# Performance work log

Hardware: AMD Instinct MI355X
Metric: run time of the kernel (lower is better)

Reference implementation:

```python
"""One layer of a conditioned hybrid bidirectional encoder trunk with parallel head groups, applied to two request groups that share the same weights.

Layer (Conformer macaron with adaLN conditioning):
  x += 1/2 * g1 * SwiGLU_1(mod(rmsnorm(x), sh1, sc1))
  x += g2 * W_out[ SWA-GQA-with-sink heads || MLA heads ](mod(rmsnorm(x), sh2, sc2))
  x += 1/2 * g3 * SwiGLU_2(mod(rmsnorm(x), sh3, sc3))
  x  = rmsnorm(x)
where (sh*, sc*, g*) = Linear(silu(c)) per sequence.

Inputs:  x_prompt (BATCH, SEQ, D_MODEL), x_sample (DEC_BATCH, DEC_SEQ, D_MODEL),
         c_prompt (BATCH, D_MODEL), c_sample (DEC_BATCH, D_MODEL), weights stacked over DEPTH.
Outputs: (y_prompt (BATCH, SEQ, D_MODEL), y_sample (DEC_BATCH, DEC_SEQ, D_MODEL)).
"""
import math
import jax, jax.numpy as jnp
from jax import lax
import numpy as np

D_MODEL = 1024
BATCH = 4
SEQ = 8192
DEPTH = 1
DEC_BATCH = 8
DEC_SEQ = 4096

D_FF = 2816
N_HEADS_A = 8
N_KV_A = 2
HEAD_DIM_A = 64
GROUP_A = N_HEADS_A // N_KV_A
WINDOW = 128
BLOCK = 128
N_HEADS_B = 8
Q_LORA = 256
KV_LORA = 128
NOPE_B = 64
ROPE_B = 32
QK_DIM_B = NOPE_B + ROPE_B
V_DIM_B = 64
ROPE_THETA = 10000.0
EPS = 1e-6
A_Q = N_HEADS_A * HEAD_DIM_A
A_KV = N_KV_A * HEAD_DIM_A
IN_WIDTH = A_Q + 2 * A_KV + Q_LORA + KV_LORA + ROPE_B
MIX_WIDTH = N_HEADS_A * HEAD_DIM_A + N_HEADS_B * V_DIM_B
N_MOD = 9


def rmsnorm(x, g):
    xf = x.astype(jnp.float32)
    y = xf * lax.rsqrt(jnp.mean(xf * xf, axis=-1, keepdims=True) + EPS)
    return (y * g.astype(jnp.float32)).astype(x.dtype)


def modulate(h, shift, scale):
    return h * (1 + scale[:, None, :]) + shift[:, None, :]


def rope(x):
    S, d = x.shape[1], x.shape[-1]
    pos = jnp.arange(S, dtype=jnp.float32)
    inv = ROPE_THETA ** (-jnp.arange(0, d, 2, dtype=jnp.float32) / d)
    ang = pos[:, None] * inv[None, :]
    cos = jnp.cos(ang)[None, :, None, :]
    sin = jnp.sin(ang)[None, :, None, :]
    xf = x.astype(jnp.float32)
    x1, x2 = xf[..., : d // 2], xf[..., d // 2:]
    out = jnp.concatenate([x1 * cos - x2 * sin, x2 * cos + x1 * sin], axis=-1)
    return out.astype(x.dtype)


def swiglu(h, wg, wu, wd):
    return (jax.nn.silu(h @ wg) * (h @ wu)) @ wd


def window_attention(q, k, v, sink):
    B, S, H, d = q.shape
    nb = S // BLOCK
    qb = q.reshape(B, nb, BLOCK, N_KV_A, GROUP_A, d)
    pad = ((0, 0), (BLOCK, BLOCK), (0, 0), (0, 0))
    kp = jnp.pad(k, pad).reshape(B, nb + 2, BLOCK, N_KV_A, d)
    vp = jnp.pad(v, pad).reshape(B, nb + 2, BLOCK, N_KV_A, d)
    kw = jnp.concatenate([kp[:, :-2], kp[:, 1:-1], kp[:, 2:]], axis=2)
    vw = jnp.concatenate([vp[:, :-2], vp[:, 1:-1], vp[:, 2:]], axis=2)
    s = jnp.einsum('bnqhgd,bnjhd->bnhgqj', qb, kw).astype(jnp.float32) / math.sqrt(d)
    qi = jnp.arange(BLOCK)[:, None]
    kj = jnp.arange(3 * BLOCK)[None, :]
    band = jnp.abs(kj - BLOCK - qi) <= WINDOW
    kpos = jnp.arange(nb)[:, None] * BLOCK + jnp.arange(3 * BLOCK)[None, :] - BLOCK
    inside = (kpos >= 0) & (kpos < S)
    mask = band[None, :, :] & inside[:, None, :]
    s = jnp.where(mask[None, :, None, None, :, :], s, -1e30)
    sk = sink.astype(jnp.float32).reshape(N_KV_A, GROUP_A)[None, None, :, :, None, None]
    m = jnp.maximum(jnp.max(s, axis=-1, keepdims=True), sk)
    p = jnp.exp(s - m)
    p = p / (jnp.sum(p, axis=-1, keepdims=True) + jnp.exp(sk - m))
    o = jnp.einsum('bnhgqj,bnjhd->bnqhgd', p.astype(v.dtype), vw)
    return o.reshape(B, S, H * d)


def dense_attention(q, k, v):
    B, S, H, dq = q.shape
    nb = S // BLOCK
    qb = q.reshape(B, nb, BLOCK, H, dq).transpose(1, 0, 2, 3, 4)
    scale = 1.0 / math.sqrt(dq)

    def one(qblk):
        s = jnp.einsum('bqhd,bkhd->bhqk', qblk, k).astype(jnp.float32) * scale
        p = jax.nn.softmax(s, axis=-1)
        return jnp.einsum('bhqk,bkhd->bqhd', p.astype(v.dtype), v)

    o = lax.map(one, qb)
    return o.transpose(1, 0, 2, 3, 4).reshape(B, S, H * v.shape[-1])


def token_mixing(h, w_in, swa_q_norm, swa_k_norm, swa_sink, mla_q_lora_norm, mla_w_uq,
                 mla_kv_lora_norm, mla_w_ukv, mla_q_norm, mla_k_norm, w_out):
    B, S, _ = h.shape
    z = h @ w_in
    cuts = np.cumsum([A_Q, A_KV, A_KV, Q_LORA, KV_LORA]).tolist()
    qa, ka, va, cq, ckv, kr = jnp.split(z, cuts, axis=-1)
    qa = rope(rmsnorm(qa.reshape(B, S, N_HEADS_A, HEAD_DIM_A), swa_q_norm))
    ka = rope(rmsnorm(ka.reshape(B, S, N_KV_A, HEAD_DIM_A), swa_k_norm))
    va = va.reshape(B, S, N_KV_A, HEAD_DIM_A)
    oa = window_attention(qa, ka, va, swa_sink)
    qb = (rmsnorm(cq, mla_q_lora_norm) @ mla_w_uq).reshape(B, S, N_HEADS_B, QK_DIM_B)
    kv = (rmsnorm(ckv, mla_kv_lora_norm) @ mla_w_ukv).reshape(B, S, N_HEADS_B, NOPE_B + V_DIM_B)
    k_nope, vb = kv[..., :NOPE_B], kv[..., NOPE_B:]
    k_rope = jnp.broadcast_to(kr[:, :, None, :], (B, S, N_HEADS_B, ROPE_B))
    kb = jnp.concatenate([k_nope, k_rope], axis=-1)
    qb = rmsnorm(qb, mla_q_norm)
    kb = rmsnorm(kb, mla_k_norm)
    qb = jnp.concatenate([qb[..., :NOPE_B], rope(qb[..., NOPE_B:])], axis=-1)
    kb = jnp.concatenate([kb[..., :NOPE_B], rope(kb[..., NOPE_B:])], axis=-1)
    ob = dense_attention(qb, kb, vb)
    return jnp.concatenate([oa, ob], axis=-1) @ w_out


def setup_inputs(seed: int = 0) -> dict:
    key = jax.random.key(seed)
    ks = jax.random.split(key, 32)
    f32 = jnp.float32

    def nrm(k, shape, std):
        return jax.random.normal(k, shape, f32) * std

    def gain(k, dim):
        return 1.0 + 0.02 * jax.random.normal(k, (DEPTH, dim), f32)

    L = DEPTH
    return {
        "x_prompt": nrm(ks[0], (BATCH, SEQ, D_MODEL), 1.0),
        "x_sample": nrm(ks[1], (DEC_BATCH, DEC_SEQ, D_MODEL), 1.0),
        "c_prompt": nrm(ks[2], (BATCH, D_MODEL), 1.0),
        "c_sample": nrm(ks[3], (DEC_BATCH, D_MODEL), 1.0),
        "ada_w": nrm(ks[4], (L, D_MODEL, N_MOD * D_MODEL), D_MODEL ** -0.5),
        "ada_b": nrm(ks[5], (L, N_MOD * D_MODEL), 0.02),
        "ffn1_norm": gain(ks[6], D_MODEL),
        "ffn1_wg": nrm(ks[7], (L, D_MODEL, D_FF), D_MODEL ** -0.5),
        "ffn1_wu": nrm(ks[8], (L, D_MODEL, D_FF), D_MODEL ** -0.5),
        "ffn1_wd": nrm(ks[9], (L, D_FF, D_MODEL), D_FF ** -0.5),
        "mix_norm": gain(ks[10], D_MODEL),
        "w_in": nrm(ks[11], (L, D_MODEL, IN_WIDTH), D_MODEL ** -0.5),
        "swa_q_norm": gain(ks[12], HEAD_DIM_A),
        "swa_k_norm": gain(ks[13], HEAD_DIM_A),
        "swa_sink": nrm(ks[14], (L, N_HEADS_A), 0.5),
        "mla_q_lora_norm": gain(ks[15], Q_LORA),
        "mla_w_uq": nrm(ks[16], (L, Q_LORA, N_HEADS_B * QK_DIM_B), Q_LORA ** -0.5),
        "mla_kv_lora_norm": gain(ks[17], KV_LORA),
        "mla_w_ukv": nrm(ks[18], (L, KV_LORA, N_HEADS_B * (NOPE_B + V_DIM_B)), KV_LORA ** -0.5),
        "mla_q_norm": gain(ks[19], QK_DIM_B),
        "mla_k_norm": gain(ks[20], QK_DIM_B),
        "w_out": nrm(ks[21], (L, MIX_WIDTH, D_MODEL), MIX_WIDTH ** -0.5),
        "ffn2_norm": gain(ks[22], D_MODEL),
        "ffn2_wg": nrm(ks[23], (L, D_MODEL, D_FF), D_MODEL ** -0.5),
        "ffn2_wu": nrm(ks[24], (L, D_MODEL, D_FF), D_MODEL ** -0.5),
        "ffn2_wd": nrm(ks[25], (L, D_FF, D_MODEL), D_FF ** -0.5),
        "final_norm": gain(ks[26], D_MODEL),
    }


def reference(x_prompt, x_sample, c_prompt, c_sample, ada_w, ada_b, ffn1_norm, ffn1_wg, ffn1_wu,
              ffn1_wd, mix_norm, w_in, swa_q_norm, swa_k_norm, swa_sink, mla_q_lora_norm, mla_w_uq,
              mla_kv_lora_norm, mla_w_ukv, mla_q_norm, mla_k_norm, w_out, ffn2_norm, ffn2_wg,
              ffn2_wu, ffn2_wd, final_norm):
    def trunk(x, c):
        for l in range(DEPTH):
            mod = jax.nn.silu(c) @ ada_w[l] + ada_b[l]
            sh1, sc1, g1, sh2, sc2, g2, sh3, sc3, g3 = jnp.split(mod, N_MOD, axis=-1)
            h = modulate(rmsnorm(x, ffn1_norm[l]), sh1, sc1)
            x = x + 0.5 * g1[:, None, :] * swiglu(h, ffn1_wg[l], ffn1_wu[l], ffn1_wd[l])
            h = modulate(rmsnorm(x, mix_norm[l]), sh2, sc2)
            y = token_mixing(h, w_in[l], swa_q_norm[l], swa_k_norm[l], swa_sink[l],
                             mla_q_lora_norm[l], mla_w_uq[l], mla_kv_lora_norm[l], mla_w_ukv[l],
                             mla_q_norm[l], mla_k_norm[l], w_out[l])
            x = x + g2[:, None, :] * y
            h = modulate(rmsnorm(x, ffn2_norm[l]), sh3, sc3)
            x = x + 0.5 * g3[:, None, :] * swiglu(h, ffn2_wg[l], ffn2_wu[l], ffn2_wd[l])
            x = rmsnorm(x, final_norm[l])
        return x

    y_prompt = trunk(x_prompt, c_prompt)
    y_sample = trunk(x_sample, c_sample)
    return (y_prompt, y_sample)
```

## Files before the change

kernel.hip:

```cpp
#include <hip/hip_runtime.h>
#include <hip/hip_cooperative_groups.h>
#include <cstdio>
#include <cstdint>
namespace cg = cooperative_groups;
namespace pg8 {
#define PG8_LAS __attribute__((address_space(3)))
typedef unsigned short bf16_t;
typedef short bf16x8 __attribute__((ext_vector_type(8)));
typedef float f32x4 __attribute__((ext_vector_type(4)));
typedef unsigned u32x4 __attribute__((ext_vector_type(4)));
constexpr int BM = 256, BK = 64, HALF = 128, HTB = HALF * BK * 2  , STAGE_BYTES = 8 * HTB, NXCD = 8, WGM = 8;

__host__ __device__ __forceinline__ int lds_byte(int r, int c) { const int st = (r >> 4) * 2 + (c >> 5), rr = r & 15, cc = c & 31, ob = rr * 64 + cc * 2; return st * 1024 + (ob ^ (((ob >> 9) & 1) << 5)); }
__host__ __device__ __forceinline__ void stage_rc(int b, int& R, int& C) { const int st = b / 1024, sb = b % 1024, swz = sb ^ (((sb >> 9) & 1) << 5); R = (st >> 1) * 16 + swz / 64; C = (st & 1) * 32 + (swz % 64) / 2; }
__host__ __device__ __forceinline__ int perm32(int rho) { const int n = rho >> 4, i = rho & 15; return 8 * (i >> 2) + 4 * n + (i & 3); }
struct Unit { int pm, pn; };
struct Gemm { const bf16_t* A; const bf16_t* Bt; int M, N, K, lda; };

struct StaticOrder {
    int nM, nN, nwg, G, c;
    __host__ __device__ void init(int M, int N, int G_, int c_) { nM = M / BM; nN = N / BM; nwg = nM * nN; G = G_; c = c_; }
    __host__ __device__ bool next(int i, Unit& u) const {
        const long L = (long)i * G + c; if (L >= nwg) return false;
        int wgid = (int)L; { const int q = nwg / NXCD, r = nwg % NXCD, xcd = wgid % NXCD, off = wgid / NXCD; wgid = (xcd < r ? xcd * (q + 1) : r * (q + 1) + (xcd - r) * q) + off; }
// ... 391 lines not shown
            for (int e = 0; e < 4; ++e) { const float y1 = a[e] * rstd * gq0[e], y2 = b[e] * rstd * gq1[e]; o0[e] = y1 * cs[e] - y2 * sn[e]; o1[e] = y2 * cs[e] + y1 * sn[e]; }
            u32x2 w; w.x = pk2(o0[0], o0[1]); w.y = pk2(o0[2], o0[3]); *pq0 = w; w.x = pk2(o1[0], o1[1]); w.y = pk2(o1[2], o1[3]); *pq1 = w;
        }
        {
            const float a[4] = {bflo(wk0.x), bfhi(wk0.x), bflo(wk0.y), bfhi(wk0.y)}, b[4] = {bflo(wk1.x), bfhi(wk1.x), bflo(wk1.y), bfhi(wk1.y)};
            float ss = 0.f;
#pragma unroll
            for (int e = 0; e < 4; ++e) ss += a[e] * a[e] + b[e] * b[e];
            const float rstd = 1.0f / sqrtf(oct_sum(ss) * (1.0f / 64.0f) + EPS);
            float o0[4], o1[4];
#pragma unroll
            for (int e = 0; e < 4; ++e) { const float y1 = a[e] * rstd * gk0[e], y2 = b[e] * rstd * gk1[e]; o0[e] = y1 * cs[e] - y2 * sn[e]; o1[e] = y2 * cs[e] + y1 * sn[e]; }
            if (kact) { u32x2 w; w.x = pk2(o0[0], o0[1]); w.y = pk2(o0[2], o0[3]); *pk0 = w; w.x = pk2(o1[0], o1[1]); w.y = pk2(o1[2], o1[3]); *pk1 = w; }
        }
        {
            const float a0 = bflo(wc.x), a1 = bfhi(wc.x), a2 = bflo(wc.y), a3 = bfhi(wc.y);
            const float rstd = 1.0f / sqrtf(wave_sum((a0 * a0 + a1 * a1) + (a2 * a2 + a3 * a3)) * (1.0f / 256.0f) + EPS);
            u32x2 o; o.x = pk2(a0 * rstd * gc0, a1 * rstd * gc1); o.y = pk2(a2 * rstd * gc2, a3 * rstd * gc3); *pc = o;
        }
        {
            const float a0 = bflo(wv), a1 = bfhi(wv);
            const float rstd = 1.0f / sqrtf(wave_sum(a0 * a0 + a1 * a1) * (1.0f / 128.0f) + EPS);
            *pv = pk2(a0 * rstd * gv0, a1 * rstd * gv1);
        }
    }
}

__device__ __forceinline__ void post2_phase(bf16_t* QB, const bf16_t* KV, const bf16_t* Z, bf16_t* KB, int Smask, const float* gq, const float* gk, int wave, int lane) {
    const int gw = blockIdx.x * NWAVES + wave, NGW = gridDim.x * NWAVES;
    const int sub = lane & 7, h = lane >> 3;
    float gqn[8], gkn[8], gqr[4], gkr[4], invf[2];
#pragma unroll
    for (int e = 0; e < 8; ++e) { gqn[e] = gq[8 * sub + e]; gkn[e] = gk[8 * sub + e]; }
#pragma unroll
    for (int e = 0; e < 2; ++e) { const int i = 2 * sub + e; invf[e] = exp2f(-(float)i * (LOG2_THETA / 16.0f)); gqr[e] = gq[64 + i]; gqr[2 + e] = gq[80 + i]; gkr[e] = gk[64 + i]; gkr[2 + e] = gk[80 + i]; }
    const float qscl = 0.10206207261596577f * LOG2E;
    for (int m = gw; m < GM; m += NGW) {
        bf16_t* q = QB + (size_t)m * 768 + h * 96; const bf16_t* kv = KV + (size_t)m * 1024 + h * 128; bf16_t* kb = KB + (size_t)m * 768 + h * 96;
        const bf16_t* kr = Z + (size_t)m * ZW + 1152;
        const u32x4 wq = *(const u32x4*)(q + 8 * sub); const unsigned wqa = *(const unsigned*)(q + 64 + 2 * sub), wqb = *(const unsigned*)(q + 80 + 2 * sub);
        const u32x4 wk = *(const u32x4*)(kv + 8 * sub); const unsigned wka = *(const unsigned*)(kr + 2 * sub), wkb = *(const unsigned*)(kr + 16 + 2 * sub);
        const float pos = (float)(m & Smask);
        float sn[2], cs[2];
#pragma unroll
        for (int e = 0; e < 2; ++e) sincosf(pos * invf[e], &sn[e], &cs[e]);
        {
            const float n[8] = {bflo(wq.x), bfhi(wq.x), bflo(wq.y), bfhi(wq.y), bflo(wq.z), bfhi(wq.z), bflo(wq.w), bfhi(wq.w)};
            const float r0[2] = {bflo(wqa), bfhi(wqa)}, r1[2] = {bflo(wqb), bfhi(wqb)};
            float ss = r0[0] * r0[0] + r0[1] * r0[1] + r1[0] * r1[0] + r1[1] * r1[1];
#pragma unroll
            for (int e = 0; e < 8; ++e) ss += n[e] * n[e];
            const float rstd = 1.0f / sqrtf(oct_sum(ss) * (1.0f / 96.0f) + EPS) * qscl;
            u32x4 o; o.x = pk2(n[0] * rstd * gqn[0], n[1] * rstd * gqn[1]); o.y = pk2(n[2] * rstd * gqn[2], n[3] * rstd * gqn[3]);
            o.z = pk2(n[4] * rstd * gqn[4], n[5] * rstd * gqn[5]); o.w = pk2(n[6] * rstd * gqn[6], n[7] * rstd * gqn[7]);
            float a[2], b[2];
#pragma unroll
            for (int e = 0; e < 2; ++e) { const float y0 = r0[e] * rstd * gqr[e], y1 = r1[e] * rstd * gqr[2 + e]; a[e] = y0 * cs[e] - y1 * sn[e]; b[e] = y1 * cs[e] + y0 * sn[e]; }
            *(u32x4*)(q + 8 * sub) = o; *(unsigned*)(q + 64 + 2 * sub) = pk2(a[0], a[1]); *(unsigned*)(q + 80 + 2 * sub) = pk2(b[0], b[1]);
        }
        {
            const float n[8] = {bflo(wk.x), bfhi(wk.x), bflo(wk.y), bfhi(wk.y), bflo(wk.z), bfhi(wk.z), bflo(wk.w), bfhi(wk.w)};
            const float r0[2] = {bflo(wka), bfhi(wka)}, r1[2] = {bflo(wkb), bfhi(wkb)};
            float ss = r0[0] * r0[0] + r0[1] * r0[1] + r1[0] * r1[0] + r1[1] * r1[1];
#pragma unroll
            for (int e = 0; e < 8; ++e) ss += n[e] * n[e];
            const float rstd = 1.0f / sqrtf(oct_sum(ss) * (1.0f / 96.0f) + EPS);
            u32x4 o; o.x = pk2(n[0] * rstd * gkn[0], n[1] * rstd * gkn[1]); o.y = pk2(n[2] * rstd * gkn[2], n[3] * rstd * gkn[3]);
            o.z = pk2(n[4] * rstd * gkn[4], n[5] * rstd * gkn[5]); o.w = pk2(n[6] * rstd * gkn[6], n[7] * rstd * gkn[7]);
            float a[2], b[2];
#pragma unroll
            for (int e = 0; e < 2; ++e) { const float y0 = r0[e] * rstd * gkr[e], y1 = r1[e] * rstd * gkr[2 + e]; a[e] = y0 * cs[e] - y1 * sn[e]; b[e] = y1 * cs[e] + y0 * sn[e]; }
            *(u32x4*)(kb + 8 * sub) = o; *(unsigned*)(kb + 64 + 2 * sub) = pk2(a[0], a[1]); *(unsigned*)(kb + 80 + 2 * sub) = pk2(b[0], b[1]);
        }
    }
}

#define XB_TMO      128
#define XB_XCNT(j)  (256  + 64 * (j))
#define XB_XSUB(j)  (1280 + 64 * (j))
#define XB_XGEN(j)  (2304 + 64 * (j))
#define XB_TOP      3328
#define XB_TOPGEN   3392
#define XCD_BAR_WORDS 3456
#define XB_SPIN_CAP (1u << 22)

__device__ __forceinline__ unsigned xb_ld(unsigned* p)              { return __hip_atomic_load(p, __ATOMIC_RELAXED, __HIP_MEMORY_SCOPE_AGENT); }
__device__ __forceinline__ unsigned xb_add(unsigned* p, unsigned v) { return __hip_atomic_fetch_add(p, v, __ATOMIC_RELAXED, __HIP_MEMORY_SCOPE_AGENT); }
__device__ __forceinline__ unsigned xb_xcc_id() { return (unsigned)__builtin_amdgcn_s_getreg((3 << 11) | 20) & 0xFu; }
#define XB_SPIN(cond, bar) do { unsigned _sp = 0; while (cond) { __builtin_amdgcn_s_sleep(1); \
    if ((++_sp & 255u) == 0u) { if (xb_ld(&(bar)[XB_TMO])) break; if (_sp > XB_SPIN_CAP) { atomicAdd(&(bar)[XB_TMO], 1u); break; } } } } while (0)

struct XcdBarrier {
    unsigned* bar; unsigned x;
    volatile LAS unsigned* st;
};

__device__ __forceinline__ XcdBarrier xcd_barrier_post(unsigned* bar, volatile LAS unsigned* st, bool leader) {
    XcdBarrier b; b.bar = bar; b.x = xb_xcc_id(); b.st = st;
    if (leader) (void)xb_add(&bar[XB_XCNT(b.x)], 1u);
    return b;
}
__device__ __forceinline__ void xcd_barrier_complete(unsigned* bar, unsigned x, unsigned& nloc, unsigned& nx) {
    const unsigned G = gridDim.x * gridDim.y * gridDim.z;
    unsigned sum, cnt, mine, sp = 0u;
    for (;;) {
        sum = 0u; cnt = 0u; mine = 0u;
#pragma unroll
        for (unsigned j = 0; j < 16; ++j) { const unsigned c = xb_ld(&bar[XB_XCNT(j)]); sum += c; cnt += (c > 0u) ? 1u : 0u; mine = (j == x) ? c : mine; }
        if (sum == G) break;
        __builtin_amdgcn_s_sleep(1);
        if ((++sp & 255u) == 0u) { if (xb_ld(&bar[XB_TMO])) break; if (sp > XB_SPIN_CAP) { atomicAdd(&bar[XB_TMO], 1u); break; } }
    }
    nloc = mine > 0u ? mine : 1u; nx = cnt > 0u ? cnt : 1u;
}

__device__ __forceinline__ void xcd_barrier(const XcdBarrier& b, bool leader) {
    asm volatile("s_waitcnt vmcnt(0)" ::: "memory");
    __syncthreads();
    if (leader) {
        unsigned* bar = b.bar;
        __builtin_amdgcn_s_waitcnt(0);
        unsigned nloc = b.st[0], nx = b.st[1];
        if (nloc == 0u) { xcd_barrier_complete(bar, b.x, nloc, nx); b.st[0] = nloc; b.st[1] = nx; }
        const unsigned old = xb_add(&bar[XB_XSUB(b.x)], 1u);
        const unsigned gen = old / nloc;
        if (old + 1u == (gen + 1u) * nloc) {
            __builtin_amdgcn_fence(__ATOMIC_RELEASE, "agent");
            asm volatile("s_waitcnt vmcnt(0)" ::: "memory");
            const unsigned og = xb_add(&bar[XB_TOP], 1u);
            const unsigned tg = og / nx;
            if (og + 1u == (tg + 1u) * nx) xb_add(&bar[XB_TOPGEN], 1u);
            else XB_SPIN(xb_ld(&bar[XB_TOPGEN]) == tg, bar);
            __builtin_amdgcn_fence(__ATOMIC_ACQUIRE, "agent");
            xb_add(&bar[XB_XGEN(b.x)], 1u);
            asm volatile("s_waitcnt vmcnt(0)" ::: "memory");
        } else {
            XB_SPIN(xb_ld(&bar[XB_XGEN(b.x)]) == gen, bar);
            __builtin_amdgcn_fence(__ATOMIC_ACQUIRE, "agent");
            asm volatile("s_waitcnt vmcnt(0)" ::: "memory");
        }
    }
    __syncthreads();
}

__device__ __forceinline__ int crow(int r, int hi) { return (r & 3) + 8 * (r >> 2) + 4 * hi; }
#define MFMA32(a, b, c) __builtin_amdgcn_mfma_f32_32x32x16_bf16((a), (b), (c), 0, 0, 0)
constexpr int ATT_VP = 192;
template <int DQ> struct AttnCfg { static constexpr int KP = DQ * 2 + 16, KBUF = 64 * KP, VBUF = 64 * ATT_VP, CPR = DQ / 8, NKCH = 64 * CPR; };

template <int DQ, bool SWA>
__device__ __forceinline__ void attn_unit(const bf16_t* Qp, int ldq, const bf16_t* Kp, int ldk, const bf16_t* Vp, int ldv, bf16_t* Op, int ldo,
                                          int S, int q0, float sink_l2, LAS unsigned char* lds, int tid, int wave, int lane) {
    typedef AttnCfg<DQ> C;
    constexpr int NKS = DQ / 16;
    LAS unsigned char* Kb = lds;
    LAS unsigned char* Vb = lds + 2 * C::KBUF;
    LAS float* scr = (LAS float*)(lds + 2 * C::KBUF + 3 * C::VBUF) + wave * 64;
    const int r = lane & 31, h = lane >> 5;
    const int qw = q0 + wave * 32;
    const bool late = wave >= 4;
    bf16x8 qf[NKS];
#pragma unroll
    for (int ks = 0; ks < NKS; ++ks) qf[ks] = *(const bf16x8*)(Qp + (size_t)(qw + r) * ldq + 16 * ks + 8 * h);
    int t_lo = 0, t_hi = S / 64;
    if (SWA) { const int lo = q0 - 128 < 0 ? 0 : q0 - 128, hi = q0 + 384 > S ? S : q0 + 384; t_lo = lo / 64; t_hi = hi / 64; }
    const int vrow = tid >> 3, vch = tid & 7;
    const int k0row = tid / C::CPR, k0ch = tid % C::CPR;
    const int k1idx = tid + 512; const bool k1on = k1idx < C::NKCH; const int k1row = k1idx / C::CPR, k1ch = k1idx % C::CPR;
    u32x4 rv, rk0, rk1 = (u32x4){0u, 0u, 0u, 0u};
    const unsigned vofs = (unsigned)(vrow * ldv + vch * 8), k0ofs = (unsigned)(k0row * ldk + k0ch * 8), k1ofs = (unsigned)(k1row * ldk + k1ch * 8);
#define ATT_GLOAD(t) do { const bf16_t* Vt_ = Vp + (size_t)(t) * 64 * ldv; const bf16_t* Kt_ = Kp + (size_t)(t) * 64 * ldk; \
        rv = *(const u32x4*)(Vt_ + vofs); rk0 = *(const u32x4*)(Kt_ + k0ofs); if (k1on) rk1 = *(const u32x4*)(Kt_ + k1ofs); } while (0)
#define ATT_LSTORE(kbyte, vbyte) do { *(LAS u32x4*)(Vb + (vbyte) + vrow * ATT_VP + vch * 16) = rv; \
        *(LAS u32x4*)(Kb + (kbyte) + k0row * C::KP + k0ch * 16) = rk0; \
        if (k1on) *(LAS u32x4*)(Kb + (kbyte) + k1row * C::KP + k1ch * 16) = rk1; } while (0)
    float mref = SWA ? sink_l2 : 0.0f;
    f32x16 o0, o1, o2, negm;
#pragma unroll
    for (int i = 0; i < 16; ++i) { o0[i] = 0.f; o1[i] = 0.f; o2[i] = 0.f; negm[i] = -mref; }
    const bf16x8 ones = (bf16x8){0x3F80, 0x3F80, 0x3F80, 0x3F80, 0x3F80, 0x3F80, 0x3F80, 0x3F80};
    bf16x8 pf[4] = {ones, ones, ones, ones};
    bool pend = false;
    const int koff = r * C::KP + 16 * h;
    const int voff = (4 * h + ((lane & 15) >> 2)) * ATT_VP + ((lane >> 4) & 1) * 32 + (lane & 3) * 8;
    auto pv = [&](const int vbyte) __attribute__((always_inline)) {
        const LAS unsigned char* vb = Vb + vbyte + voff;
        v4i16_t vl0[4], vh0[4], vl1[4], vh1[4];
#pragma unroll
        for (int s = 0; s < 4; ++s) {
            vl0[s] = __builtin_amdgcn_ds_read_tr16_b64_v4i16((LAS v4i16_t*)(vb + (16 * s) * ATT_VP));
            vh0[s] = __builtin_amdgcn_ds_read_tr16_b64_v4i16((LAS v4i16_t*)(vb + (16 * s + 8) * ATT_VP));
            vl1[s] = __builtin_amdgcn_ds_read_tr16_b64_v4i16((LAS v4i16_t*)(vb + (16 * s) * ATT_VP + 64));
            vh1[s] = __builtin_amdgcn_ds_read_tr16_b64_v4i16((LAS v4i16_t*)(vb + (16 * s + 8) * ATT_VP + 64));
        }
        __builtin_amdgcn_sched_barrier(0);
#pragma unroll
        for (int s = 0; s < 4; ++s) {
            const bf16x8 v0 = (bf16x8){vl0[s][0], vl0[s][1], vl0[s][2], vl0[s][3], vh0[s][0], vh0[s][1], vh0[s][2], vh0[s][3]};
            const bf16x8 v1 = (bf16x8){vl1[s][0], vl1[s][1], vl1[s][2], vl1[s][3], vh1[s][0], vh1[s][1], vh1[s][2], vh1[s][3]};
            o0 = MFMA32(pf[s], v0, o0);
            o1 = MFMA32(pf[s], v1, o1);
            o2 = MFMA32(pf[s], ones, o2);
        }
        __builtin_amdgcn_sched_barrier(0);
    };
    ATT_GLOAD(t_lo); ATT_LSTORE(0, 0);
    if (t_lo + 1 < t_hi) ATT_GLOAD(t_lo + 1);
    __syncthreads();
    int vprev = 2 * C::VBUF, vcur = 0, vnext = C::VBUF;
    auto step = [&](const int t, const int kcur) __attribute__((always_inline)) {
        bool need = true;
        if (SWA) need = (64 * t + 63 >= qw - 128) && (64 * t <= qw + 31 + 128);
        if (late && pend) pv(vprev);
        pend = false;
        if (need) {
            const LAS unsigned char* kb = Kb + kcur * C::KBUF + koff;
            bf16x8 ka[NKS], kc[NKS];
#pragma unroll
            for (int ks = 0; ks < NKS; ++ks) { ka[ks] = *(const LAS bf16x8*)(kb + ks * 32); kc[ks] = *(const LAS bf16x8*)(kb + 32 * C::KP + ks * 32); }
            __builtin_amdgcn_sched_barrier(0);
            f32x16 p0 = MFMA32(ka[0], qf[0], negm), p1 = MFMA32(kc[0], qf[0], negm);
#pragma unroll
            for (int ks = 1; ks < NKS; ++ks) { p0 = MFMA32(ka[ks], qf[ks], p0); p1 = MFMA32(kc[ks], qf[ks], p1); }
            __builtin_amdgcn_sched_barrier(0);
            if (SWA) {
                const int qpos = qw + r, kb0 = 64 * t + 4 * h;
#pragma unroll
                for (int i = 0; i < 16; ++i) { const int kp = kb0 + (i & 3) + 8 * (i >> 2); const int d0_ = kp - qpos, d1_ = d0_ + 32;
                    if (d0_ > 128 || d0_ < -128) p0[i] = -1e30f; if (d1_ > 128 || d1_ < -128) p1[i] = -1e30f; }
            }
            int im = 0;
#pragma unroll
            for (int i = 0; i < 16; ++i) { const int a_ = __builtin_bit_cast(int, p0[i]), b_ = __builtin_bit_cast(int, p1[i]); im = max(im, max(a_, b_)); }
            { float lo_, hi_; xhalf_pair(__builtin_bit_cast(float, im), lo_, hi_); im = max(__builtin_bit_cast(int, lo_), __builtin_bit_cast(int, hi_)); }
            const float mx = __builtin_bit_cast(float, im);
            if (__any(mx > 8.0f)) {
                const float dl = mx, alpha = __builtin_amdgcn_exp2f(-dl);
                mref += dl;
#pragma unroll
                for (int i = 0; i < 16; ++i) { p0[i] -= dl; p1[i] -= dl; negm[i] = -mref; }
                if (h == 0) scr[r] = alpha;
                asm volatile("s_waitcnt lgkmcnt(0)" ::: "memory");
#pragma unroll
                for (int g = 0; g < 4; ++g) { const f32x4 av = *(const LAS f32x4*)(scr + 8 * g + 4 * h);
#pragma unroll
                    for (int j = 0; j < 4; ++j) { o0[4 * g + j] *= av[j]; o1[4 * g + j] *= av[j]; o2[4 * g + j] *= av[j]; } }
                asm volatile("s_waitcnt lgkmcnt(0)" ::: "memory");
            }
#pragma unroll
            for (int i = 0; i < 16; ++i) { p0[i] = __builtin_amdgcn_exp2f(p0[i]); p1[i] = __builtin_amdgcn_exp2f(p1[i]); }
#pragma unroll
            for (int s2 = 0; s2 < 2; ++s2) {
                u32x4 w0, w1;
                w0.x = pk2(p0[8 * s2 + 0], p0[8 * s2 + 1]); w0.y = pk2(p0[8 * s2 + 2], p0[8 * s2 + 3]); w0.z = pk2(p0[8 * s2 + 4], p0[8 * s2 + 5]); w0.w = pk2(p0[8 * s2 + 6], p0[8 * s2 + 7]);
                w1.x = pk2(p1[8 * s2 + 0], p1[8 * s2 + 1]); w1.y = pk2(p1[8 * s2 + 2], p1[8 * s2 + 3]); w1.z = pk2(p1[8 * s2 + 4], p1[8 * s2 + 5]); w1.w = pk2(p1[8 * s2 + 6], p1[8 * s2 + 7]);
                pf[s2] = __builtin_bit_cast(bf16x8, w0); pf[2 + s2] = __builtin_bit_cast(bf16x8, w1);
            }
            __builtin_amdgcn_sched_barrier(0);
            if (!late) pv(vcur); else pend = true;
        }
        if (t + 1 < t_hi) ATT_LSTORE((kcur ^ 1) * C::KBUF, vnext);
        if (t + 2 < t_hi) ATT_GLOAD(t + 2);
        { const int tmp = vprev; vprev = vcur; vcur = vnext; vnext = tmp; }
        __syncthreads();
    };
    for (int t = t_lo; t < t_hi; t += 2) { step(t, 0); step(t + 1, 1); }
    if (late && pend) pv(vprev);
    if (SWA) { if (h == 0) scr[r] = __builtin_amdgcn_exp2f(sink_l2 - mref); asm volatile("s_waitcnt lgkmcnt(0)" ::: "memory"); }
#pragma unroll
    for (int g = 0; g < 4; ++g) { f32x4 sv = (f32x4){0.f, 0.f, 0.f, 0.f}; if (SWA) sv = *(const LAS f32x4*)(scr + 8 * g + 4 * h);
#pragma unroll
        for (int j = 0; j < 4; ++j) { const int q = qw + 8 * g + 4 * h + j; bf16_t* op = Op + (size_t)q * ldo + r; const float rl = 1.0f / (o2[4 * g + j] + sv[j]);
            op[0] = (bf16_t)f2bf(o0[4 * g + j] * rl); op[32] = (bf16_t)f2bf(o1[4 * g + j] * rl); } }
    asm volatile("s_waitcnt lgkmcnt(0)" ::: "memory");
    __syncthreads();
#undef ATT_GLOAD
#undef ATT_LSTORE
}

template <class Epi>
__device__ __forceinline__ void run_gemm(LAS unsigned char* lds, const bf16_t* A, int lda, const bf16_t* Bt, int N, int K, const Epi& E, int tid) {
    int bx = (int)blockIdx.x; asm volatile("" : "+s"(bx), "+s"(A), "+s"(Bt));
    pg8::Gemm g{A, Bt, GM, N, K, lda}; pg8::StaticOrder S; S.init(GM, N, (int)gridDim.x, bx);
    pg8::gemm_phase<Epi, pg8::StaticOrder, true, true>(lds, g, S, E, tid);
}

typedef const Args __attribute__((address_space(4)))* KArgs;
#define PHASE_BEGIN() KArgs ap = (KArgs)__builtin_amdgcn_kernarg_segment_ptr(); asm volatile("" : "+s"(ap)); \
    unsigned char* ws = ap->ws; (void)ws; \
    int lane; asm volatile("v_mbcnt_lo_u32_b32 %0, -1, 0\n\tv_mbcnt_hi_u32_b32 %0, -1, %0" : "=v"(lane)); const int wave = wave_s, tid = wave_s * 64 + lane; (void)tid; \
    const float* xin = ap->in[g]; (void)xin; float* out = ap->out + (size_t)g * GM * D; (void)out; \
    const float* mod = (const float*)(ws + WS_MOD) + (size_t)(g ? 4 : 0) * MODW; (void)mod; \
    const int S = g ? 4096 : 8192, seq_shift = g ? 12 : 13, nseq = g ? 8 : 4; (void)S; (void)seq_shift; (void)nseq
#define WSP(off) ((bf16_t*)(ws + (off)))

__global__ void __launch_bounds__(NT, 2) fwd_kernel(Args a) {
    extern __shared__ __attribute__((aligned(16))) unsigned char lds_raw[];
    cg::grid_group grid = cg::this_grid();
    LAS unsigned char* lds = (LAS unsigned char*)lds_raw;
    const int wave_s = __builtin_amdgcn_readfirstlane((int)threadIdx.x >> 6);
    volatile LAS unsigned* bar_st = (volatile LAS unsigned*)(lds + 131072);
    if (threadIdx.x < 2) bar_st[threadIdx.x] = 0u;
    __syncthreads();
    { const int g = 0; PHASE_BEGIN(); (void)xcd_barrier_post((unsigned*)(ws + WS_BAR), bar_st, tid == 0); phase0(ap, lds, tid, wave, lane); }
    grid.sync();
#define SEAM() do { const int g = 0; PHASE_BEGIN(); XcdBarrier b_; b_.bar = (unsigned*)(ws + WS_BAR); b_.x = xb_xcc_id(); b_.st = bar_st; xcd_barrier(b_, tid == 0); } while (0)

    for (int g = 0; g < 2; ++g) {
        { PHASE_BEGIN(); norm_mod_phase(xin, ap->in[6], mod, 0, seq_shift, WSP(WS_H), wave, lane); }
        SEAM();
        { PHASE_BEGIN(); run_gemm(lds, WSP(WS_H), D, WSP(WS_WGU1), 2 * FF, D, pg8::EpiSwiGLU{WSP(WS_ACT), FF}, tid); }
        SEAM();
        { PHASE_BEGIN(); run_gemm(lds, WSP(WS_ACT), FF, WSP(WS_WD1), D, FF, pg8::EpiResid<true>{xin, WSP(WS_XB), mod + 2 * D, seq_shift, 0.5f}, tid); }
        SEAM();
        { PHASE_BEGIN(); norm_mod_phase((const bf16_t*)WSP(WS_XB), ap->in[10], mod, 3 * D, seq_shift, WSP(WS_H), wave, lane); }
        SEAM();
        { PHASE_BEGIN(); run_gemm(lds, WSP(WS_H), D, WSP(WS_WIN), ZW, D, pg8::EpiPlain{WSP(WS_Z), ZW}, tid); }
        SEAM();
        { PHASE_BEGIN(); post1_phase(WSP(WS_Z), S - 1, ap->in[12], ap->in[13], ap->in[15], ap->in[17], wave, lane); }
        SEAM();
        { PHASE_BEGIN(); run_gemm(lds, WSP(WS_Z) + 768, ZW, WSP(WS_WUQ), 768, 256, pg8::EpiPlain{WSP(WS_QB), 768}, tid); }
        { PHASE_BEGIN(); run_gemm(lds, WSP(WS_Z) + 1024, ZW, WSP(WS_WUKV), 1024, 256, pg8::EpiPlain{WSP(WS_KV), 1024}, tid); }
        SEAM();
        { PHASE_BEGIN(); post2_phase(WSP(WS_QB), WSP(WS_KV), WSP(WS_Z), WSP(WS_KB), S - 1, ap->in[19], ap->in[20], wave, lane); }
        SEAM();
        {
            PHASE_BEGIN();
            bf16_t* H = WSP(WS_H); bf16_t* Z = WSP(WS_Z); bf16_t* QB = WSP(WS_QB); bf16_t* KV = WSP(WS_KV); bf16_t* KB = WSP(WS_KB);
            const int nqb = S / 256, nunits = nseq * 8 * nqb;
            const int G = (int)gridDim.x, bx = (int)blockIdx.x;
            const int vcu = (G % 8 == 0) ? (bx % 8) * (G / 8) + bx / 8 : bx;
            for (int u = vcu; u < 2 * nunits; u += G) {
                const bool dense = u < nunits; const int uu = dense ? u : u - nunits;
                const int qb = uu % nqb, hd = (uu / nqb) & 7, s = uu / (nqb * 8);
                const size_t r0 = (size_t)s * S;
                if (dense)
                    attn_unit<96, false>(QB + r0 * 768 + hd * 96, 768, KB + r0 * 768 + hd * 96, 768, KV + r0 * 1024 + hd * 128 + 64, 1024,
                                         H + r0 * 1024 + 512 + hd * 64, 1024, S, qb * 256, 0.f, lds, tid, wave, lane);
                else
                    attn_unit<64, true>(Z + r0 * ZW + hd * 64, ZW, Z + r0 * ZW + 512 + (hd >> 2) * 64, ZW, Z + r0 * ZW + 640 + (hd >> 2) * 64, ZW,
                                        H + r0 * 1024 + hd * 64, 1024, S, qb * 256, ap->in[14][hd] * LOG2E, lds, tid, wave, lane);
            }
        }
        SEAM();
        { PHASE_BEGIN(); run_gemm(lds, WSP(WS_H), D, WSP(WS_WOUT), D, D, pg8::EpiResid<false>{WSP(WS_XB), WSP(WS_XB), mod + 5 * D, seq_shift, 1.0f}, tid); }
        SEAM();
        { PHASE_BEGIN(); norm_mod_phase((const bf16_t*)WSP(WS_XB), ap->in[22], mod, 6 * D, seq_shift, WSP(WS_H), wave, lane); }
        SEAM();
        { PHASE_BEGIN(); run_gemm(lds, WSP(WS_H), D, WSP(WS_WGU2), 2 * FF, D, pg8::EpiSwiGLU{WSP(WS_ACT), FF}, tid); }
        SEAM();
        { PHASE_BEGIN(); run_gemm(lds, WSP(WS_ACT), FF, WSP(WS_WD2), D, FF, pg8::EpiResid<false>{WSP(WS_XB), WSP(WS_XB), mod + 8 * D, seq_shift, 0.5f}, tid); }
        SEAM();
        { PHASE_BEGIN(); final_norm_phase((const bf16_t*)WSP(WS_XB), out, ap->in[26], wave, lane); }
    }
}

extern "C" void kernel_launch(void* const* d_in, const int* in_sizes, int n_in, void* d_out, int out_size, void* d_ws, size_t ws_size, hipStream_t stream) {
    static int grid = 0;
    if (grid == 0) {
        int dev = 0, cus = 0, per_cu = 0;
        hipGetDevice(&dev);
        hipDeviceGetAttribute(&cus, hipDeviceAttributeMultiprocessorCount, dev);
        hipFuncSetAttribute((const void*)fwd_kernel, hipFuncAttributeMaxDynamicSharedMemorySize, LDS_BYTES);
        hipOccupancyMaxActiveBlocksPerMultiprocessor(&per_cu, (const void*)fwd_kernel, NT, LDS_BYTES);
        if (per_cu < 1) per_cu = 1;
        if (per_cu > 1) per_cu = 1;
        grid = cus * per_cu;
        if (n_in != 27 || ws_size < WS_END) fprintf(stderr, "kernel_launch: unexpected n_in %d or ws_size %zu\n", n_in, ws_size);
    }
    hipMemsetAsync((char*)d_ws, 0, CTL_ZERO_BYTES, stream);
    Args a{};
    for (int i = 0; i < 27; ++i) a.in[i] = (const float*)d_in[i];
    a.out = (float*)d_out; a.ws = (unsigned char*)d_ws;
    void* args[] = {&a};
    hipError_t e = hipLaunchCooperativeKernel((const void*)fwd_kernel, dim3(grid), dim3(NT), args, LDS_BYTES, stream);
    if (e != hipSuccess) fprintf(stderr, "cooperative launch failed: %s (grid %d)\n", hipGetErrorString(e), grid);
}
```

Before: 4.371 ms.

## Software-pipeline QK^T one tile ahead in attention and drop staggered PV waves

Restructures the attention inner loop so the QK^T MFMAs for the next K tile are issued before the softmax and PV of the current tile. The scores are kept in two rotating register sets, and pending next-tile scores are corrected when the running max changes. The scheme where late waves deferred PV by one tile is removed. V is now double-buffered instead of triple-buffered, and K/V global loads and LDS stores are split and staggered by one tile. This aims to overlap exp/softmax VALU work with matrix work and to cut LDS use. In exchange it needs more accumulator registers and drops the trailing __syncthreads, which could hurt occupancy or correctness if LDS is reused right after.

```diff
diff --git a/kernel.hip b/kernel.hip
--- a/kernel.hip
+++ b/kernel.hip
@@ -567,13 +567,12 @@
 __device__ __forceinline__ void attn_unit(const bf16_t* Qp, int ldq, const bf16_t* Kp, int ldk, const bf16_t* Vp, int ldv, bf16_t* Op, int ldo,
                                           int S, int q0, float sink_l2, LAS unsigned char* lds, int tid, int wave, int lane) {
     typedef AttnCfg<DQ> C;
-    constexpr int NKS = DQ / 16;
+    constexpr int NKS = DQ / 16, NKH = NKS / 2;
     LAS unsigned char* Kb = lds;
     LAS unsigned char* Vb = lds + 2 * C::KBUF;
-    LAS float* scr = (LAS float*)(lds + 2 * C::KBUF + 3 * C::VBUF) + wave * 64;
+    LAS float* scr = (LAS float*)(lds + 2 * C::KBUF + 2 * C::VBUF) + wave * 64;
     const int r = lane & 31, h = lane >> 5;
     const int qw = q0 + wave * 32;
-    const bool late = wave >= 4;
     bf16x8 qf[NKS];
 #pragma unroll
     for (int ks = 0; ks < NKS; ++ks) qf[ks] = *(const bf16x8*)(Qp + (size_t)(qw + r) * ldq + 16 * ks + 8 * h);
@@ -584,60 +583,50 @@
     const int k1idx = tid + 512; const bool k1on = k1idx < C::NKCH; const int k1row = k1idx / C::CPR, k1ch = k1idx % C::CPR;
     u32x4 rv, rk0, rk1 = (u32x4){0u, 0u, 0u, 0u};
     const unsigned vofs = (unsigned)(vrow * ldv + vch * 8), k0ofs = (unsigned)(k0row * ldk + k0ch * 8), k1ofs = (unsigned)(k1row * ldk + k1ch * 8);
-#define ATT_GLOAD(t) do { const bf16_t* Vt_ = Vp + (size_t)(t) * 64 * ldv; const bf16_t* Kt_ = Kp + (size_t)(t) * 64 * ldk; \
-        rv = *(const u32x4*)(Vt_ + vofs); rk0 = *(const u32x4*)(Kt_ + k0ofs); if (k1on) rk1 = *(const u32x4*)(Kt_ + k1ofs); } while (0)
-#define ATT_LSTORE(kbyte, vbyte) do { *(LAS u32x4*)(Vb + (vbyte) + vrow * ATT_VP + vch * 16) = rv; \
-        *(LAS u32x4*)(Kb + (kbyte) + k0row * C::KP + k0ch * 16) = rk0; \
-        if (k1on) *(LAS u32x4*)(Kb + (kbyte) + k1row * C::KP + k1ch * 16) = rk1; } while (0)
+#define ATT_GLOAD_V(t) do { rv = *(const u32x4*)(Vp + (size_t)(t) * 64 * ldv + vofs); } while (0)
+#define ATT_GLOAD_K(t) do { const bf16_t* Kt_ = Kp + (size_t)(t) * 64 * ldk; rk0 = *(const u32x4*)(Kt_ + k0ofs); if (k1on) rk1 = *(const u32x4*)(Kt_ + k1ofs); } while (0)
+#define ATT_LSTORE_V(b) do { *(LAS u32x4*)(Vb + (b) * C::VBUF + vrow * ATT_VP + vch * 16) = rv; } while (0)
+#define ATT_LSTORE_K(b) do { *(LAS u32x4*)(Kb + (b) * C::KBUF + k0row * C::KP + k0ch * 16) = rk0; \
+        if (k1on) *(LAS u32x4*)(Kb + (b) * C::KBUF + k1row * C::KP + k1ch * 16) = rk1; } while (0)
+#define ATT_NEED(t) (!SWA || ((64 * (t) + 63 >= qw - 128) && (64 * (t) <= qw + 31 + 128)))
     float mref = SWA ? sink_l2 : 0.0f;
     f32x16 o0, o1, o2, negm;
 #pragma unroll
     for (int i = 0; i < 16; ++i) { o0[i] = 0.f; o1[i] = 0.f; o2[i] = 0.f; negm[i] = -mref; }
     const bf16x8 ones = (bf16x8){0x3F80, 0x3F80, 0x3F80, 0x3F80, 0x3F80, 0x3F80, 0x3F80, 0x3F80};
-    bf16x8 pf[4] = {ones, ones, ones, ones};
-    bool pend = false;
     const int koff = r * C::KP + 16 * h;
     const int voff = (4 * h + ((lane & 15) >> 2)) * ATT_VP + ((lane >> 4) & 1) * 32 + (lane & 3) * 8;
-    auto pv = [&](const int vbyte) __attribute__((always_inline)) {
-        const LAS unsigned char* vb = Vb + vbyte + voff;
-        v4i16_t vl0[4], vh0[4], vl1[4], vh1[4];
-#pragma unroll
-        for (int s = 0; s < 4; ++s) {
-            vl0[s] = __builtin_amdgcn_ds_read_tr16_b64_v4i16((LAS v4i16_t*)(vb + (16 * s) * ATT_VP));
-            vh0[s] = __builtin_amdgcn_ds_read_tr16_b64_v4i16((LAS v4i16_t*)(vb + (16 * s + 8) * ATT_VP));
-            vl1[s] = __builtin_amdgcn_ds_read_tr16_b64_v4i16((LAS v4i16_t*)(vb + (16 * s) * ATT_VP + 64));
-            vh1[s] = __builtin_amdgcn_ds_read_tr16_b64_v4i16((LAS v4i16_t*)(vb + (16 * s + 8) * ATT_VP + 64));
-        }
+    auto qk = [&](f32x16& P0, f32x16& P1, const int kbuf) __attribute__((always_inline)) {
+        const LAS unsigned char* kb = Kb + kbuf * C::KBUF + koff;
+        bf16x8 ka[NKH], kc[NKH];
+#pragma unroll
+        for (int ks = 0; ks < NKH; ++ks) { ka[ks] = *(const LAS bf16x8*)(kb + ks * 32); kc[ks] = *(const LAS bf16x8*)(kb + 32 * C::KP + ks * 32); }
         __builtin_amdgcn_sched_barrier(0);
-#pragma unroll
-        for (int s = 0; s < 4; ++s) {
-            const bf16x8 v0 = (bf16x8){vl0[s][0], vl0[s][1], vl0[s][2], vl0[s][3], vh0[s][0], vh0[s][1], vh0[s][2], vh0[s][3]};
-            const bf16x8 v1 = (bf16x8){vl1[s][0], vl1[s][1], vl1[s][2], vl1[s][3], vh1[s][0], vh1[s][1], vh1[s][2], vh1[s][3]};
-            o0 = MFMA32(pf[s], v0, o0);
-            o1 = MFMA32(pf[s], v1, o1);
-            o2 = MFMA32(pf[s], ones, o2);
-        }
+        P0 = MFMA32(ka[0], qf[0], negm); P1 = MFMA32(kc[0], qf[0], negm);
+#pragma unroll
+        for (int ks = 1; ks < NKH; ++ks) { P0 = MFMA32(ka[ks], qf[ks], P0); P1 = MFMA32(kc[ks], qf[ks], P1); }
+        bf16x8 kd[NKH], ke[NKH];
+#pragma unroll
+        for (int ks = 0; ks < NKH; ++ks) { kd[ks] = *(const LAS bf16x8*)(kb + (NKH + ks) * 32); ke[ks] = *(const LAS bf16x8*)(kb + 32 * C::KP + (NKH + ks) * 32); }
+        __builtin_amdgcn_sched_barrier(0);
+#pragma unroll
+        for (int ks = 0; ks < NKH; ++ks) { P0 = MFMA32(kd[ks], qf[NKH + ks], P0); P1 = MFMA32(ke[ks], qf[NKH + ks], P1); }
         __builtin_amdgcn_sched_barrier(0);
     };
-    ATT_GLOAD(t_lo); ATT_LSTORE(0, 0);
-    if (t_lo + 1 < t_hi) ATT_GLOAD(t_lo + 1);
+    ATT_GLOAD_K(t_lo); ATT_GLOAD_V(t_lo); ATT_LSTORE_K(0); ATT_LSTORE_V(0);
+    if (t_lo + 1 < t_hi) { ATT_GLOAD_K(t_lo + 1); ATT_LSTORE_K(1); ATT_GLOAD_V(t_lo + 1); }
+    if (t_lo + 2 < t_hi) ATT_GLOAD_K(t_lo + 2);
     __syncthreads();
-    int vprev = 2 * C::VBUF, vcur = 0, vnext = C::VBUF;
-    auto step = [&](const int t, const int kcur) __attribute__((always_inline)) {
-        bool need = true;
-        if (SWA) need = (64 * t + 63 >= qw - 128) && (64 * t <= qw + 31 + 128);
-        if (late && pend) pv(vprev);
-        pend = false;
+    f32x16 pA, pA1, pB, pB1;
+#pragma unroll
+    for (int i = 0; i < 16; ++i) { pA[i] = 0.f; pA1[i] = 0.f; pB[i] = 0.f; pB1[i] = 0.f; }
+    if (ATT_NEED(t_lo)) qk(pA, pA1, 0);
+    __syncthreads();
+    auto step = [&](const int t, const int kcur, f32x16& p0, f32x16& p1, f32x16& n0, f32x16& n1) __attribute__((always_inline)) {
+        const bool more1 = (t + 1 < t_hi), more2 = (t + 2 < t_hi), more3 = (t + 3 < t_hi);
+        const bool need = ATT_NEED(t), needn = more1 && ATT_NEED(t + 1);
+        if (needn) qk(n0, n1, kcur ^ 1);
         if (need) {
-            const LAS unsigned char* kb = Kb + kcur * C::KBUF + koff;
-            bf16x8 ka[NKS], kc[NKS];
-#pragma unroll
-            for (int ks = 0; ks < NKS; ++ks) { ka[ks] = *(const LAS bf16x8*)(kb + ks * 32); kc[ks] = *(const LAS bf16x8*)(kb + 32 * C::KP + ks * 32); }
-            __builtin_amdgcn_sched_barrier(0);
-            f32x16 p0 = MFMA32(ka[0], qf[0], negm), p1 = MFMA32(kc[0], qf[0], negm);
-#pragma unroll
-            for (int ks = 1; ks < NKS; ++ks) { p0 = MFMA32(ka[ks], qf[ks], p0); p1 = MFMA32(kc[ks], qf[ks], p1); }
-            __builtin_amdgcn_sched_barrier(0);
             if (SWA) {
                 const int qpos = qw + r, kb0 = 64 * t + 4 * h;
 #pragma unroll
@@ -654,6 +643,10 @@
                 mref += dl;
 #pragma unroll
                 for (int i = 0; i < 16; ++i) { p0[i] -= dl; p1[i] -= dl; negm[i] = -mref; }
+                if (needn) {
+#pragma unroll
+                    for (int i = 0; i < 16; ++i) { n0[i] -= dl; n1[i] -= dl; }
+                }
                 if (h == 0) scr[r] = alpha;
                 asm volatile("s_waitcnt lgkmcnt(0)" ::: "memory");
 #pragma unroll
@@ -664,6 +657,7 @@
             }
 #pragma unroll
             for (int i = 0; i < 16; ++i) { p0[i] = __builtin_amdgcn_exp2f(p0[i]); p1[i] = __builtin_amdgcn_exp2f(p1[i]); }
+            bf16x8 pf[4];
 #pragma unroll
             for (int s2 = 0; s2 < 2; ++s2) {
                 u32x4 w0, w1;
@@ -671,16 +665,30 @@
                 w1.x = pk2(p1[8 * s2 + 0], p1[8 * s2 + 1]); w1.y = pk2(p1[8 * s2 + 2], p1[8 * s2 + 3]); w1.z = pk2(p1[8 * s2 + 4], p1[8 * s2 + 5]); w1.w = pk2(p1[8 * s2 + 6], p1[8 * s2 + 7]);
                 pf[s2] = __builtin_bit_cast(bf16x8, w0); pf[2 + s2] = __builtin_bit_cast(bf16x8, w1);
             }
-            __builtin_amdgcn_sched_barrier(0);
-            if (!late) pv(vcur); else pend = true;
-        }
-        if (t + 1 < t_hi) ATT_LSTORE((kcur ^ 1) * C::KBUF, vnext);
-        if (t + 2 < t_hi) ATT_GLOAD(t + 2);
-        { const int tmp = vprev; vprev = vcur; vcur = vnext; vnext = tmp; }
+            const LAS unsigned char* vb = Vb + kcur * C::VBUF + voff;
+#pragma unroll
+            for (int sh = 0; sh < 2; ++sh) {
+                v4i16_t vl0[2], vh0[2], vl1[2], vh1[2];
+#pragma unroll
+                for (int s = 0; s < 2; ++s) { const int sa = 2 * sh + s;
+                    vl0[s] = __builtin_amdgcn_ds_read_tr16_b64_v4i16((LAS v4i16_t*)(vb + (16 * sa) * ATT_VP));
+                    vh0[s] = __builtin_amdgcn_ds_read_tr16_b64_v4i16((LAS v4i16_t*)(vb + (16 * sa + 8) * ATT_VP));
+                    vl1[s] = __builtin_amdgcn_ds_read_tr16_b64_v4i16((LAS v4i16_t*)(vb + (16 * sa) * ATT_VP + 64));
+                    vh1[s] = __builtin_amdgcn_ds_read_tr16_b64_v4i16((LAS v4i16_t*)(vb + (16 * sa + 8) * ATT_VP + 64)); }
+#pragma unroll
+                for (int s = 0; s < 2; ++s) { const int sa = 2 * sh + s;
+                    const bf16x8 v0 = (bf16x8){vl0[s][0], vl0[s][1], vl0[s][2], vl0[s][3], vh0[s][0], vh0[s][1], vh0[s][2], vh0[s][3]};
+                    const bf16x8 v1 = (bf16x8){vl1[s][0], vl1[s][1], vl1[s][2], vl1[s][3], vh1[s][0], vh1[s][1], vh1[s][2], vh1[s][3]};
+                    o0 = MFMA32(pf[sa], v0, o0); o1 = MFMA32(pf[sa], v1, o1); o2 = MFMA32(pf[sa], ones, o2); }
+            }
+        }
+        if (more2) ATT_LSTORE_K(kcur);
+        if (more1) ATT_LSTORE_V(kcur ^ 1);
+        if (more3) ATT_GLOAD_K(t + 3);
+        if (more2) ATT_GLOAD_V(t + 2);
         __syncthreads();
     };
-    for (int t = t_lo; t < t_hi; t += 2) { step(t, 0); step(t + 1, 1); }
-    if (late && pend) pv(vprev);
+    for (int t = t_lo; t < t_hi; t += 2) { step(t, 0, pA, pA1, pB, pB1); step(t + 1, 1, pB, pB1, pA, pA1); }
     if (SWA) { if (h == 0) scr[r] = __builtin_amdgcn_exp2f(sink_l2 - mref); asm volatile("s_waitcnt lgkmcnt(0)" ::: "memory"); }
 #pragma unroll
     for (int g = 0; g < 4; ++g) { f32x4 sv = (f32x4){0.f, 0.f, 0.f, 0.f}; if (SWA) sv = *(const LAS f32x4*)(scr + 8 * g + 4 * h);
@@ -688,9 +696,11 @@
         for (int j = 0; j < 4; ++j) { const int q = qw + 8 * g + 4 * h + j; bf16_t* op = Op + (size_t)q * ldo + r; const float rl = 1.0f / (o2[4 * g + j] + sv[j]);
             op[0] = (bf16_t)f2bf(o0[4 * g + j] * rl); op[32] = (bf16_t)f2bf(o1[4 * g + j] * rl); } }
     asm volatile("s_waitcnt lgkmcnt(0)" ::: "memory");
-    __syncthreads();
-#undef ATT_GLOAD
-#undef ATT_LSTORE
+#undef ATT_GLOAD_V
+#undef ATT_GLOAD_K
+#undef ATT_LSTORE_V
+#undef ATT_LSTORE_K
+#undef ATT_NEED
 }
 
 template <class Epi>
```

New measurement: 4.316 ms. No clear change (-1.3%).
